# Kernel tuning notes

Hardware: AMD Instinct MI355X
Metric: run time of the kernel (lower is better)

The kernel has to match this reference:

```python
import jax, jax.numpy as jnp
from jax import lax
import numpy as np

D_MODEL = 1024
BATCH = 32
SEQ = 2048
DEPTH = 2
DEC_BATCH = 4
DEC_SEQ = 4096

GRID_W = 64
ATTN_HEADS = 8
ATTN_HEAD_DIM = 64
ATTN_WIDTH = ATTN_HEADS * ATTN_HEAD_DIM
WIN_ROWS = 8
WIN_COLS = 16
QBLK_COLS = 16
KBLK_COLS = QBLK_COLS + WIN_COLS
N_CBLK = GRID_W // QBLK_COLS
SSM_HEADS = 8
SSM_HEAD_DIM = 64
SSM_WIDTH = SSM_HEADS * SSM_HEAD_DIM
SSM_GROUPS = 2
SSM_STATE = 128
CONV_W = 5
CONV_DIM = SSM_WIDTH + 2 * SSM_GROUPS * SSM_STATE
CHUNK = 128
D_MIX = ATTN_WIDTH + SSM_WIDTH
D_IN_PROJ = 3 * ATTN_WIDTH + SSM_WIDTH + CONV_DIM + 2 * SSM_HEADS
SPLITS = [ATTN_WIDTH, 2 * ATTN_WIDTH, 3 * ATTN_WIDTH, 3 * ATTN_WIDTH + SSM_WIDTH,
          3 * ATTN_WIDTH + SSM_WIDTH + CONV_DIM]
D_FF = 2816
ALPHA = (2 * DEPTH) ** 0.25
BETA = (8 * DEPTH) ** -0.25
LN_EPS = 1e-5
RMS_EPS = 1e-6


def layer_norm(x, g, b):
    x32 = x.astype(jnp.float32)
    mu = jnp.mean(x32, axis=-1, keepdims=True)
    xc = x32 - mu
    var = jnp.mean(xc * xc, axis=-1, keepdims=True)
    y = xc * lax.rsqrt(var + LN_EPS) * g.astype(jnp.float32) + b.astype(jnp.float32)
    return y.astype(x.dtype)


def rms_norm(x, g):
    x32 = x.astype(jnp.float32)
    y = x32 * lax.rsqrt(jnp.mean(x32 * x32, axis=-1, keepdims=True) + RMS_EPS)
    return y * g.astype(jnp.float32)


def swiglu_ffn(x, w_gate, w_up, w_down):
    return (jax.nn.silu(x @ w_gate) * (x @ w_up)) @ w_down


def neighbourhood_attention(q, k, v, rpb):
    bsz, t, h, dh = q.shape
    rows = t // GRID_W
    kr = min(WIN_ROWS, rows)
    qcol = np.arange(GRID_W).reshape(N_CBLK, QBLK_COLS)
    kstart = np.clip(np.arange(N_CBLK) * QBLK_COLS - WIN_COLS // 2, 0, GRID_W - KBLK_COLS)
    kcol = kstart[:, None] + np.arange(KBLK_COLS)
    cstart = np.clip(qcol - WIN_COLS // 2, 0, GRID_W - WIN_COLS)
    col_valid = (kcol[:, None, :] >= cstart[:, :, None]) & (kcol[:, None, :] < cstart[:, :, None] + WIN_COLS)
    col_off = np.clip(kcol[:, None, :] - qcol[:, :, None] + WIN_COLS - 1, 0, 2 * WIN_COLS - 2)
    rpb_cols = jnp.where(col_valid, rpb[:, :, col_off].astype(jnp.float32), -jnp.inf)

    qg = q.reshape(bsz, rows, N_CBLK, QBLK_COLS, h, dh)
    kg_cols = k.reshape(bsz, rows, GRID_W, h, dh)[:, :, kcol]
    vg_cols = v.reshape(bsz, rows, GRID_W, h, dh)[:, :, kcol]

    def row_block(r):
        rs = jnp.clip(r - kr // 2, 0, rows - kr)
        k_blk = lax.dynamic_slice_in_dim(kg_cols, rs, kr, axis=1)
        v_blk = lax.dynamic_slice_in_dim(vg_cols, rs, kr, axis=1)
        q_blk = lax.dynamic_index_in_dim(qg, r, axis=1, keepdims=False)
        row_off = rs + jnp.arange(kr) - r + (WIN_ROWS - 1)
        bias = jnp.take(rpb_cols, row_off, axis=1).transpose(0, 2, 3, 1, 4)
        s = jnp.einsum('bjqhd,brjkhd->bhjqrk', q_blk, k_blk).astype(jnp.float32) + bias[None]
        p = jax.nn.softmax(s.reshape(s.shape[:4] + (kr * KBLK_COLS,)), axis=-1).reshape(s.shape)
        o = jnp.einsum('bhjqrk,brjkhd->bjqhd', p.astype(v.dtype), v_blk)
        return o.reshape(bsz, GRID_W, h, dh)

    out = lax.map(row_block, jnp.arange(rows))
    return jnp.moveaxis(out, 0, 1).reshape(bsz, t, h * dh)


def ssd_chunked(x, dt, a, b_mat, c_mat):
    bsz, t, h, p = x.shape
    g, n = b_mat.shape[2], b_mat.shape[3]
    e = h // g
    nc = t // CHUNK
    xd = (x.astype(jnp.float32) * dt[..., None]).reshape(bsz, nc, CHUNK, g, e, p)
    la = (dt * a).reshape(bsz, nc, CHUNK, g, e).transpose(0, 3, 4, 1, 2)
    a_cum = jnp.cumsum(la, axis=-1)
    bc = b_mat.astype(jnp.float32).reshape(bsz, nc, CHUNK, g, n)
    cc = c_mat.astype(jnp.float32).reshape(bsz, nc, CHUNK, g, n)
    cb = jnp.einsum('bclgn,bcsgn->bgcls', cc, bc)
    seg = a_cum[..., :, None] - a_cum[..., None, :]
    causal = np.tril(np.ones((CHUNK, CHUNK), dtype=bool))
    decay = jnp.exp(jnp.where(causal, seg, -jnp.inf))
    y_diag = jnp.einsum('bgcls,bgecls,bcsgep->bclgep', cb, decay, xd)
    decay_states = jnp.exp(a_cum[..., -1:] - a_cum)
    states = jnp.einsum('bclgn,bgecl,bclgep->bcgepn', bc, decay_states, xd)
    chunk_decay = jnp.exp(a_cum[..., -1])

    def step(hstate, inp):
        st, dec = inp
        return hstate * dec[..., None, None] + st, hstate

    _, prev = lax.scan(step, jnp.zeros_like(states[:, 0]),
                       (jnp.moveaxis(states, 1, 0), jnp.moveaxis(chunk_decay, 3, 0)))
    prev = jnp.moveaxis(prev, 0, 1)
    y_off = jnp.einsum('bclgn,bcgepn,bgecl->bclgep', cc, prev, jnp.exp(a_cum))
    return (y_diag + y_off).reshape(bsz, t, h, p)


def dwconv_centred(u, w, b):
    c = u.shape[-1]
    out = lax.conv_general_dilated(u, w[:, None, :].astype(u.dtype), window_strides=(1,),
                                   padding=[(CONV_W // 2, CONV_W // 2)],
                                   dimension_numbers=('NWC', 'WIO', 'NWC'), feature_group_count=c)
    return out + b


def ssd_mixer(z, xbc, dt_raw, conv_w, conv_b, dt_bias, a_log, d_skip, norm_g):
    bsz, t = z.shape[:2]
    xbc = jax.nn.silu(dwconv_centred(xbc, conv_w, conv_b))
    xs = xbc[..., :SSM_WIDTH].reshape(bsz, t, SSM_HEADS, SSM_HEAD_DIM)
    bm = xbc[..., SSM_WIDTH:SSM_WIDTH + SSM_GROUPS * SSM_STATE].reshape(bsz, t, SSM_GROUPS, SSM_STATE)
    cm = xbc[..., SSM_WIDTH + SSM_GROUPS * SSM_STATE:].reshape(bsz, t, SSM_GROUPS, SSM_STATE)
    dt = jax.nn.softplus(dt_raw.astype(jnp.float32).reshape(bsz, t, 2, SSM_HEADS) + dt_bias.astype(jnp.float32))
    a = -jnp.exp(a_log.astype(jnp.float32))
    y_f = ssd_chunked(xs, dt[:, :, 0], a[0], bm, cm)
    y_b = ssd_chunked(xs[:, ::-1], dt[:, ::-1, 1], a[1], bm[:, ::-1], cm[:, ::-1])[:, ::-1]
    y = y_f + y_b + d_skip.astype(jnp.float32)[:, None] * xs.astype(jnp.float32)
    y = y.reshape(bsz, t, SSM_WIDTH)
    return rms_norm(y * jax.nn.silu(z.astype(jnp.float32)), norm_g).astype(z.dtype)


def hybrid_mixer(x, w_in, conv_w, conv_b, dt_bias, a_log, d_skip, ssm_norm_g, attn_norm_g, rpb, w_out):
    bsz, t, _ = x.shape
    proj = x @ w_in
    q, k, v, z, xbc, dt_raw = jnp.split(proj, SPLITS, axis=-1)
    q = q.reshape(bsz, t, ATTN_HEADS, ATTN_HEAD_DIM) * (ATTN_HEAD_DIM ** -0.5)
    k = k.reshape(bsz, t, ATTN_HEADS, ATTN_HEAD_DIM)
    v = v.reshape(bsz, t, ATTN_HEADS, ATTN_HEAD_DIM)
    attn = rms_norm(neighbourhood_attention(q, k, v, rpb), attn_norm_g).astype(x.dtype)
    ssm = ssd_mixer(z, xbc, dt_raw, conv_w, conv_b, dt_bias, a_log, d_skip, ssm_norm_g)
    return jnp.concatenate([attn, ssm], axis=-1) @ w_out


def setup_inputs(seed: int = 0) -> dict:
    key = jax.random.key(seed)
    ks = jax.random.split(key, 26)
    nrm = lambda k, shape, s: jax.random.normal(k, shape, jnp.float32) * s
    dt0 = jnp.exp(jax.random.uniform(ks[10], (DEPTH, 2, SSM_HEADS), jnp.float32,
                                     minval=float(np.log(1e-3)), maxval=float(np.log(1e-1))))
    return {
        "x_prompt": nrm(ks[0], (BATCH, SEQ, D_MODEL), 1.0),
        "x_sample": nrm(ks[1], (DEC_BATCH, DEC_SEQ, D_MODEL), 1.0),
        "ffn1_w_gate": nrm(ks[2], (DEPTH, D_MODEL, D_FF), D_MODEL ** -0.5),
        "ffn1_w_up": nrm(ks[3], (DEPTH, D_MODEL, D_FF), D_MODEL ** -0.5),
        "ffn1_w_down": nrm(ks[4], (DEPTH, D_FF, D_MODEL), BETA * D_FF ** -0.5),
        "ln1_g": 1.0 + nrm(ks[5], (DEPTH, D_MODEL), 0.02),
        "ln1_b": nrm(ks[6], (DEPTH, D_MODEL), 0.02),
        "w_in": nrm(ks[7], (DEPTH, D_MODEL, D_IN_PROJ), D_MODEL ** -0.5),
        "conv_w": nrm(ks[8], (DEPTH, CONV_W, CONV_DIM), CONV_W ** -0.5),
        "conv_b": nrm(ks[9], (DEPTH, CONV_DIM), 0.01),
        "dt_bias": dt0 + jnp.log(-jnp.expm1(-dt0)),
        "a_log": jnp.log(jax.random.uniform(ks[11], (DEPTH, 2, SSM_HEADS), jnp.float32, minval=1.0, maxval=16.0)),
        "d_skip": 1.0 + nrm(ks[12], (DEPTH, SSM_HEADS), 0.02),
        "ssm_norm_g": 1.0 + nrm(ks[13], (DEPTH, SSM_WIDTH), 0.02),
        "attn_norm_g": 1.0 + nrm(ks[14], (DEPTH, ATTN_WIDTH), 0.02),
        "rpb": nrm(ks[15], (DEPTH, ATTN_HEADS, 2 * WIN_ROWS - 1, 2 * WIN_COLS - 1), 0.1),
        "w_out": nrm(ks[16], (DEPTH, D_MIX, D_MODEL), BETA * D_MIX ** -0.5),
        "ln2_g": 1.0 + nrm(ks[17], (DEPTH, D_MODEL), 0.02),
        "ln2_b": nrm(ks[18], (DEPTH, D_MODEL), 0.02),
        "ffn2_w_gate": nrm(ks[19], (DEPTH, D_MODEL, D_FF), D_MODEL ** -0.5),
        "ffn2_w_up": nrm(ks[20], (DEPTH, D_MODEL, D_FF), D_MODEL ** -0.5),
        "ffn2_w_down": nrm(ks[21], (DEPTH, D_FF, D_MODEL), BETA * D_FF ** -0.5),
        "ln3_g": 1.0 + nrm(ks[22], (DEPTH, D_MODEL), 0.02),
        "ln3_b": nrm(ks[23], (DEPTH, D_MODEL), 0.02),
    }


def reference(x_prompt, x_sample, ffn1_w_gate, ffn1_w_up, ffn1_w_down, ln1_g, ln1_b, w_in, conv_w, conv_b,
              dt_bias, a_log, d_skip, ssm_norm_g, attn_norm_g, rpb, w_out, ln2_g, ln2_b,
              ffn2_w_gate, ffn2_w_up, ffn2_w_down, ln3_g, ln3_b):
    def trunk(x):
        for l in range(DEPTH):
            x = layer_norm(ALPHA * x + 0.5 * swiglu_ffn(x, ffn1_w_gate[l], ffn1_w_up[l], ffn1_w_down[l]),
                           ln1_g[l], ln1_b[l])
            mix = hybrid_mixer(x, w_in[l], conv_w[l], conv_b[l], dt_bias[l], a_log[l], d_skip[l],
                               ssm_norm_g[l], attn_norm_g[l], rpb[l], w_out[l])
            x = layer_norm(ALPHA * x + mix, ln2_g[l], ln2_b[l])
            x = layer_norm(ALPHA * x + 0.5 * swiglu_ffn(x, ffn2_w_gate[l], ffn2_w_up[l], ffn2_w_down[l]),
                           ln3_g[l], ln3_b[l])
        return x

    y_prompt = trunk(x_prompt)
    y_sample = trunk(x_sample)
    return (y_prompt, y_sample)
```

## Files before the change

kernel.hip:

```cpp
#include <hip/hip_runtime.h>
#include <hip/hip_cooperative_groups.h>
#include <cstdio>
#include <cstdint>
namespace cg = cooperative_groups;
namespace pg8 {
#define PG8_LAS __attribute__((address_space(3)))
typedef unsigned short bf16_t;
typedef short bf16x8 __attribute__((ext_vector_type(8)));
typedef float f32x4 __attribute__((ext_vector_type(4)));
typedef unsigned u32x4 __attribute__((ext_vector_type(4)));
constexpr int BM = 256, BK = 64, HALF = 128, HTB = HALF * BK * 2  , STAGE_BYTES = 8 * HTB, NXCD = 8, WGM = 8;

__host__ __device__ __forceinline__ int lds_byte(int r, int c) { const int st = (r >> 4) * 2 + (c >> 5), rr = r & 15, cc = c & 31, ob = rr * 64 + cc * 2; return st * 1024 + (ob ^ (((ob >> 9) & 1) << 5)); }
__host__ __device__ __forceinline__ void stage_rc(int b, int& R, int& C) { const int st = b / 1024, sb = b % 1024, swz = sb ^ (((sb >> 9) & 1) << 5); R = (st >> 1) * 16 + swz / 64; C = (st & 1) * 32 + (swz % 64) / 2; }
__host__ __device__ __forceinline__ int perm32(int rho) { const int n = rho >> 4, i = rho & 15; return 8 * (i >> 2) + 4 * n + (i & 3); }

struct Unit { int pm, pn; };
struct Gemm { const bf16_t* A; const bf16_t* Bt; int M, N, K; };

struct StaticOrder {
    int nM, nN, nwg, G, c;
    __host__ __device__ void init(int M, int N, int G_, int c_) { nM = M / BM; nN = N / BM; nwg = nM * nN; G = G_; c = c_; }
    __host__ __device__ bool next(int i, Unit& u) const {
        const long L = (long)i * G + c; if (L >= nwg) return false;
// ... 496 lines not shown
#pragma unroll
        for (int i = 0; i < 4; ++i) { const float pz = __builtin_amdgcn_exp2f(sacc[kt][i] - mx); sacc[kt][i] = pz; l += pz; } }
    l += __shfl_xor(l, 16); l += __shfl_xor(l, 32);
    f32x4 o[4];
#pragma unroll
    for (int dt = 0; dt < 4; ++dt) o[dt] = (f32x4){0.f, 0.f, 0.f, 0.f};
    const LAS unsigned char* vb = lds + hh * VHEAD + (kstart + 4 * fq + ((lane & 15) >> 2)) * VPITCH + 8 * (lane & 3);
#pragma unroll
    for (int ks = 0; ks < 8; ++ks) {
        u32x4 pw; pw.x = pkbf(sacc[2 * ks][0], sacc[2 * ks][1]); pw.y = pkbf(sacc[2 * ks][2], sacc[2 * ks][3]); pw.z = pkbf(sacc[2 * ks + 1][0], sacc[2 * ks + 1][1]); pw.w = pkbf(sacc[2 * ks + 1][2], sacc[2 * ks + 1][3]);
        const bf16x8v pf = __builtin_bit_cast(bf16x8v, pw);
#pragma unroll
        for (int dt = 0; dt < 4; ++dt) {
            const s16x4v lo = __builtin_amdgcn_ds_read_tr16_b64_v4i16((LAS s16x4v*)(vb + ks * 64 * VPITCH + 32 * dt));
            const s16x4v hi = __builtin_amdgcn_ds_read_tr16_b64_v4i16((LAS s16x4v*)(vb + (ks * 64 + 16) * VPITCH + 32 * dt));
            const bf16x8v vf = __builtin_shufflevector(lo, hi, 0, 1, 2, 3, 4, 5, 6, 7);
            o[dt] = MFMA16(vf, pf, o[dt]); } }
    const float inv = 1.f / l; float ssq = 0.f;
#pragma unroll
    for (int dt = 0; dt < 4; ++dt) { o[dt] = o[dt] * inv; ssq += (o[dt][0] * o[dt][0] + o[dt][1] * o[dt][1]) + (o[dt][2] * o[dt][2] + o[dt][3] * o[dt][3]); }
    ssq += __shfl_xor(ssq, 16); ssq += __shfl_xor(ssq, 32);
    if (fq == 0) atomicAdd(SSQA + qtok, ssq);
#pragma unroll
    for (int dt = 0; dt < 4; ++dt) { const f32x4 gv = *(const f32x4*)(gattn + h * 64 + 16 * dt + 4 * fq); const f32x4 ov = o[dt] * gv;
        u32x2 w; w.x = pkbf(ov[0], ov[1]); w.y = pkbf(ov[2], ov[3]); *(u32x2*)(MIX + (size_t)qtok * 1024 + h * 64 + 16 * dt + 4 * fq) = w; }
}

typedef float f32x16 __attribute__((ext_vector_type(16)));
#define MFMA32(a, b, c) __builtin_amdgcn_mfma_f32_32x32x16_bf16((a), (b), (c), 0, 0, 0)
constexpr float LOG2E = 1.4426950408889634f;
constexpr int TPITCH = 272;
__device__ __forceinline__ void conv_item(int it, const bf16* RAW, const float* DTraw, const float* cw, const float* cb, const float* dt_bias, const float* a_log,
                                          bf16* XT, bf16* BT, bf16* BTOK, bf16* CTOK, float* CUM, float* DTA, float* WST, LAS unsigned char* lds, int tid, int wave, int lane) {
    const int ck = it >> 3, sl = it & 7, m0 = ck * 128; int s0, T; seq_of_row(m0, s0, T); const int tl0 = m0 - s0;
    const int cg = tid & 15, tg = tid >> 4, c0 = 128 * sl + 8 * cg;
    float x[8][8];
#pragma unroll
    for (int i = 0; i < 8; ++i) { const int tt = tl0 + 4 * tg - 2 + i; u32x4 v = {0u, 0u, 0u, 0u};
        if (tt >= 0 && tt < T) v = *(const u32x4*)(RAW + (size_t)(s0 + tt) * 1024 + c0);
        x[i][0] = bf_lo(v.x); x[i][1] = bf_hi(v.x); x[i][2] = bf_lo(v.y); x[i][3] = bf_hi(v.y); x[i][4] = bf_lo(v.z); x[i][5] = bf_hi(v.z); x[i][6] = bf_lo(v.w); x[i][7] = bf_hi(v.w); }
    float o[4][8];
    { const f32x4 b0 = *(const f32x4*)(cb + c0), b1 = *(const f32x4*)(cb + c0 + 4);
#pragma unroll
      for (int tk = 0; tk < 4; ++tk) { o[tk][0] = b0[0]; o[tk][1] = b0[1]; o[tk][2] = b0[2]; o[tk][3] = b0[3]; o[tk][4] = b1[0]; o[tk][5] = b1[1]; o[tk][6] = b1[2]; o[tk][7] = b1[3]; }
#pragma unroll
      for (int j = 0; j < 5; ++j) { const f32x4 w0 = *(const f32x4*)(cw + j * 1024 + c0), w1 = *(const f32x4*)(cw + j * 1024 + c0 + 4);
#pragma unroll
          for (int tk = 0; tk < 4; ++tk) { o[tk][0] += x[tk + j][0] * w0[0]; o[tk][1] += x[tk + j][1] * w0[1]; o[tk][2] += x[tk + j][2] * w0[2]; o[tk][3] += x[tk + j][3] * w0[3];
              o[tk][4] += x[tk + j][4] * w1[0]; o[tk][5] += x[tk + j][5] * w1[1]; o[tk][6] += x[tk + j][6] * w1[2]; o[tk][7] += x[tk + j][7] * w1[3]; } }
#pragma unroll
      for (int tk = 0; tk < 4; ++tk)
#pragma unroll
          for (int e = 0; e < 8; ++e) o[tk][e] = silu_f(o[tk][e]); }
    __syncthreads();
    if (sl >= 4) { bf16* dst = (sl < 6 ? BTOK : CTOK) + (size_t)(m0 + 4 * tg) * 256 + 128 * (sl & 1) + 8 * cg;
#pragma unroll
        for (int tk = 0; tk < 4; ++tk) { u32x4 w; w.x = pkbf(o[tk][0], o[tk][1]); w.y = pkbf(o[tk][2], o[tk][3]); w.z = pkbf(o[tk][4], o[tk][5]); w.w = pkbf(o[tk][6], o[tk][7]); *(u32x4*)(dst + (size_t)tk * 256) = w; } }
    if (sl < 6) {
#pragma unroll
        for (int e = 0; e < 8; ++e) { u32x2 w; w.x = pkbf(o[0][e], o[1][e]); w.y = pkbf(o[2][e], o[3][e]); *(LAS u32x2*)(lds + (8 * cg + e) * TPITCH + 8 * tg) = w; }
        __syncthreads();
        bf16* dbase = sl < 4 ? XT + ((size_t)ck * 16 + 4 * sl) * 4096 : BT + ((size_t)ck * 8 + 4 * (sl - 4)) * 4096;
#pragma unroll
        for (int i = 0; i < 4; ++i) { const int r_ = tid & 31, pc = (tid >> 5) & 15;
            *(u32x4*)(dbase + (size_t)i * 4096 + (pc * 32 + r_) * 8) = *(const LAS u32x4*)(lds + (32 * i + r_) * TPITCH + 16 * pc); }
    }
    if (sl == 0) {
#pragma unroll
        for (int q = 0; q < 2; ++q) { const int sr = 2 * wave + q, dir = sr >> 3;
            const float a = -expf(a_log[sr]) * LOG2E, bias = dt_bias[sr];
            const float dt0 = softplus_f(DTraw[(size_t)(m0 + 2 * lane) * 16 + sr] + bias), dt1 = softplus_f(DTraw[(size_t)(m0 + 2 * lane + 1) * 16 + sr] + bias);
            const float v0 = dt0 * a, v1 = dt1 * a; float inc = v0 + v1;
#pragma unroll
            for (int ofs = 1; ofs < 64; ofs <<= 1) { const float t = __shfl_up(inc, ofs); if (lane >= ofs) inc += t; }
            const float excl = inc - (v0 + v1), total = __shfl(inc, 63);
            float c0_, c1_;
            if (dir == 0) { c0_ = excl + v0; c1_ = inc; } else { c0_ = total - excl; c1_ = total - excl - v0; }
            const float tot = total;
            const size_t off = ((size_t)ck * 16 + sr) * 128 + 2 * lane;
            *(pg8::f32x2e*)(CUM + off) = (pg8::f32x2e){c0_, c1_}; *(pg8::f32x2e*)(DTA + off) = (pg8::f32x2e){dt0, dt1};
            ((unsigned*)WST)[off >> 1] = pkbf(__builtin_amdgcn_exp2f(tot - c0_) * dt0, __builtin_amdgcn_exp2f(tot - c1_) * dt1); }
    }
}
struct S12Ops { bf16x8v bf[8]; u32x4 xr[8]; u32x4 w[8]; };
__device__ __forceinline__ void s12_load(S12Ops& o, int ck, int g, int h, int sr, int pt, int nt, int r, int hh, const bf16* XT, const bf16* BT, const bf16* WSTb) {
    const bf16* bp = BT + ((size_t)ck * 8 + 4 * g + nt) * 4096 + (hh * 32 + r) * 8;
    const bf16* xp = XT + ((size_t)ck * 16 + 2 * h + pt) * 4096 + (hh * 32 + r) * 8;
    const bf16* wp = WSTb + ((size_t)ck * 16 + sr) * 128 + 8 * hh;
#pragma unroll
    for (int kk = 0; kk < 8; ++kk) { o.bf[kk] = *(const bf16x8v*)(bp + kk * 512); o.xr[kk] = *(const u32x4*)(xp + kk * 512); o.w[kk] = *(const u32x4*)(wp + 16 * kk); }
}
__device__ __forceinline__ void s12_unit(int u, const bf16* XT, const bf16* BT, const float* CUM, const bf16* WSTb, bf16* PREV, int wave, int lane) {
    int b, h, dir, c0, nc;
    if (u < 64) { b = u >> 4; h = (u & 15) >> 1; dir = u & 1; c0 = 512 + b * 32; nc = 32; } else { const int v = u - 64; b = v >> 4; h = (v & 15) >> 1; dir = v & 1; c0 = b * 16; nc = 16; }
    const int g = h >> 2, sr = dir * 8 + h, pt = wave >> 2, nt = wave & 3, r = lane & 31, hh = lane >> 5;
    f32x16 prev;
#pragma unroll
    for (int i = 0; i < 16; ++i) prev[i] = 0.f;
    S12Ops cur; s12_load(cur, dir == 0 ? c0 : c0 + nc - 1, g, h, sr, pt, nt, r, hh, XT, BT, WSTb);
    for (int ci = 0; ci < nc; ++ci) { const int ck = dir == 0 ? c0 + ci : c0 + nc - 1 - ci;
        S12Ops nxt; { const int cin = ci + 1 < nc ? ci + 1 : ci; s12_load(nxt, dir == 0 ? c0 + cin : c0 + nc - 1 - cin, g, h, sr, pt, nt, r, hh, XT, BT, WSTb); }
        const float cd = __builtin_amdgcn_exp2f(CUM[((size_t)ck * 16 + sr) * 128 + (dir == 0 ? 127 : 0)]);
        bf16* pp = PREV + (((size_t)ck * 8 + h) * 2 + dir) * 8192 + pt * 4096 + r * 8 + 4 * hh;
#pragma unroll
        for (int q = 0; q < 4; ++q) { u32x2 w; w.x = pkbf(prev[4 * q], prev[4 * q + 1]); w.y = pkbf(prev[4 * q + 2], prev[4 * q + 3]);
            *(u32x2*)(pp + ((2 * nt + (q >> 1)) * 2 + (q & 1)) * 256) = w; }
        f32x16 st;
#pragma unroll
        for (int i = 0; i < 16; ++i) st[i] = 0.f;
#pragma unroll
        for (int kk = 0; kk < 8; ++kk) { const u32x4 xr = cur.xr[kk], wv = cur.w[kk];
            u32x4 xw; xw.x = pkbf(bf_lo(xr.x) * bf_lo(wv.x), bf_hi(xr.x) * bf_hi(wv.x)); xw.y = pkbf(bf_lo(xr.y) * bf_lo(wv.y), bf_hi(xr.y) * bf_hi(wv.y));
            xw.z = pkbf(bf_lo(xr.z) * bf_lo(wv.z), bf_hi(xr.z) * bf_hi(wv.z)); xw.w = pkbf(bf_lo(xr.w) * bf_lo(wv.w), bf_hi(xr.w) * bf_hi(wv.w));
            st = MFMA32(cur.bf[kk], __builtin_bit_cast(bf16x8v, xw), st); }
        prev = prev * cd + st;
        cur = nxt;
    }
}
constexpr int S3_BM = 0, S3_CM = 34816, S3_XT = 69632, S3_CUM = 139264, S3_DT = 143360;
__device__ __forceinline__ void s3_unit(int u, const bf16* XT, const bf16* BTOK, const bf16* CTOK, const float* CUM, const float* DTA, const bf16* PREV, const bf16* Zb, const float* d_skip, const float* gssm,
                                        bf16* MIX, float* SSQS, LAS unsigned char* lds, int tid, int wave, int lane_) {
    int lane = lane_; asm volatile("" : "+v"(lane));
    const int ck = u >> 1, g = u & 1, m0 = ck * 128;
    __syncthreads();
    { asm volatile("" : "+v"(tid));
      u32x4 vb[4], vc[4], vx[8];
#pragma unroll
      for (int i = 0; i < 4; ++i) { const int id = i * 512 + tid, row = id >> 4, pc = id & 15; vb[i] = *(const u32x4*)(BTOK + (size_t)(m0 + row) * 256 + 128 * g + 8 * pc); vc[i] = *(const u32x4*)(CTOK + (size_t)(m0 + row) * 256 + 128 * g + 8 * pc); }
#pragma unroll
      for (int i = 0; i < 8; ++i) { const int r_ = tid & 31, pc = (tid >> 5) & 15; vx[i] = *(const u32x4*)(XT + ((size_t)ck * 16 + 8 * g + i) * 4096 + (pc * 32 + r_) * 8); }
      const int a4 = tid & 255, hl_ = a4 >> 6, dr_ = (a4 >> 5) & 1, e4 = a4 & 31;
      const f32x4 vs = *(const f32x4*)((tid < 256 ? CUM : DTA) + ((size_t)ck * 16 + dr_ * 8 + 4 * g + hl_) * 128 + 4 * e4);
#pragma unroll
      for (int i = 0; i < 4; ++i) { const int id = i * 512 + tid, row = id >> 4, pc = id & 15; *(LAS u32x4*)(lds + S3_BM + row * TPITCH + 16 * pc) = vb[i]; *(LAS u32x4*)(lds + S3_CM + row * TPITCH + 16 * pc) = vc[i]; }
#pragma unroll
      for (int i = 0; i < 8; ++i) { const int r_ = tid & 31, pc = (tid >> 5) & 15; *(LAS u32x4*)(lds + S3_XT + (32 * i + r_) * TPITCH + 16 * pc) = vx[i]; }
      *(LAS f32x4*)(lds + (tid < 256 ? S3_CUM : S3_DT) + ((hl_ * 2 + dr_) * 128 + 4 * e4) * 4) = vs; }
    __syncthreads();
    const int hl = wave >> 1, half = wave & 1, h = 4 * g + hl, r = lane & 31, hh = lane >> 5;
    const float dskip = d_skip[h];
    const LAS float* cumf = (const LAS float*)(lds + S3_CUM) + (hl * 2) * 128; const LAS float* cumb = cumf + 128;
    const LAS float* dtf = (const LAS float*)(lds + S3_DT) + (hl * 2) * 128; const LAS float* dtb = dtf + 128;
    for (int lbi = 0; lbi < 2; ++lbi) { const int lb = 2 * half + lbi, l = 32 * lb + r;
        const float Af_l = cumf[l], Sb_l = cumb[l];
        bf16x8v cf[8];
#pragma unroll
        for (int kk = 0; kk < 8; ++kk) cf[kk] = *(const LAS bf16x8v*)(lds + S3_CM + l * TPITCH + 32 * kk + 16 * hh);
        f32x16 yacc[2];
#pragma unroll
        for (int pb = 0; pb < 2; ++pb)
#pragma unroll
            for (int i = 0; i < 16; ++i) yacc[pb][i] = 0.f;
#pragma unroll
        for (int sb = 0; sb < 4; ++sb) {
            f32x16 cbt;
#pragma unroll
            for (int i = 0; i < 16; ++i) cbt[i] = 0.f;
#pragma unroll
            for (int kk = 0; kk < 8; ++kk) { const bf16x8v bmf = *(const LAS bf16x8v*)(lds + S3_BM + (32 * sb + r) * TPITCH + 32 * kk + 16 * hh); cbt = MFMA32(bmf, cf[kk], cbt); }
#pragma unroll
            for (int q = 0; q < 4; ++q) { const int sbase = 32 * sb + 8 * q + 4 * hh;
                const f32x4 af = *(const LAS f32x4*)(cumf + sbase), sbv = *(const LAS f32x4*)(cumb + sbase), df = *(const LAS f32x4*)(dtf + sbase), db = *(const LAS f32x4*)(dtb + sbase);
#pragma unroll
                for (int e = 0; e < 4; ++e) { const int sidx = sbase + e;
                    const float fw = sidx <= l ? __builtin_amdgcn_exp2f(Af_l - af[e]) * df[e] : 0.f;
                    const float bw = sidx >= l ? __builtin_amdgcn_exp2f(Sb_l - sbv[e]) * db[e] : 0.f;
                    cbt[4 * q + e] = cbt[4 * q + e] * (fw + bw) + (sidx == l ? dskip : 0.f); } }
#pragma unroll
            for (int ks = 0; ks < 2; ++ks) {
                u32x4 gw_; gw_.x = pkbf(cbt[8 * ks], cbt[8 * ks + 1]); gw_.y = pkbf(cbt[8 * ks + 2], cbt[8 * ks + 3]); gw_.z = pkbf(cbt[8 * ks + 4], cbt[8 * ks + 5]); gw_.w = pkbf(cbt[8 * ks + 6], cbt[8 * ks + 7]);
                const bf16x8v gf = __builtin_bit_cast(bf16x8v, gw_);
#pragma unroll
                for (int pb = 0; pb < 2; ++pb) { const LAS unsigned char* xa = lds + S3_XT + (64 * hl + 32 * pb + r) * TPITCH + 2 * (32 * sb + 16 * ks + 4 * hh);
                    const s16x4v lo = *(const LAS s16x4v*)xa, hi = *(const LAS s16x4v*)(xa + 16);
                    yacc[pb] = MFMA32(__builtin_shufflevector(lo, hi, 0, 1, 2, 3, 4, 5, 6, 7), gf, yacc[pb]); } }
        }
#pragma unroll
        for (int dir = 0; dir < 2; ++dir) { const float el = __builtin_amdgcn_exp2f(dir == 0 ? Af_l : Sb_l);
#pragma unroll
            for (int pb = 0; pb < 2; ++pb) { f32x16 ua;
#pragma unroll
                for (int i = 0; i < 16; ++i) ua[i] = 0.f;
                const bf16* pp = PREV + (((size_t)ck * 8 + h) * 2 + dir) * 8192 + pb * 4096 + (hh * 32 + r) * 8;
#pragma unroll
                for (int kk = 0; kk < 8; ++kk) { const bf16x8v pf = *(const bf16x8v*)(pp + kk * 512); ua = MFMA32(pf, cf[kk], ua); }
                yacc[pb] = yacc[pb] + ua * el; } }
        const size_t mrow = (size_t)(m0 + l); float ssq = 0.f;
#pragma unroll
        for (int pb = 0; pb < 2; ++pb)
#pragma unroll
            for (int q = 0; q < 4; ++q) { const int pc = h * 64 + 32 * pb + 8 * q + 4 * hh; const u32x2 zv = *(const u32x2*)(Zb + mrow * 512 + pc); const f32x4 gv = *(const f32x4*)(gssm + pc);
                const float v0 = yacc[pb][4 * q] * silu_f(bf_lo(zv.x)), v1 = yacc[pb][4 * q + 1] * silu_f(bf_hi(zv.x)), v2 = yacc[pb][4 * q + 2] * silu_f(bf_lo(zv.y)), v3 = yacc[pb][4 * q + 3] * silu_f(bf_hi(zv.y));
                ssq += (v0 * v0 + v1 * v1) + (v2 * v2 + v3 * v3);
                u32x2 w; w.x = pkbf(v0 * gv[0], v1 * gv[1]); w.y = pkbf(v2 * gv[2], v3 * gv[3]); *(u32x2*)(MIX + mrow * 1024 + 512 + pc) = w; }
        ssq += __shfl_xor(ssq, 32);
        if (hh == 0) atomicAdd(SSQS + mrow, ssq);
    }
}

__device__ __forceinline__ void gate_norm_row(int m, int lane, const float* Y, const bf16* Z, const float* g, bf16* MIX) {
    const f32x4 y0 = *(const f32x4*)(Y + (size_t)m * 512 + 8 * lane), y1 = *(const f32x4*)(Y + (size_t)m * 512 + 8 * lane + 4);
    const u32x4 zv = *(const u32x4*)(Z + (size_t)m * 512 + 8 * lane);
    float v[8] = {y0[0] * silu_f(bf_lo(zv.x)), y0[1] * silu_f(bf_hi(zv.x)), y0[2] * silu_f(bf_lo(zv.y)), y0[3] * silu_f(bf_hi(zv.y)),
                  y1[0] * silu_f(bf_lo(zv.z)), y1[1] * silu_f(bf_hi(zv.z)), y1[2] * silu_f(bf_lo(zv.w)), y1[3] * silu_f(bf_hi(zv.w))};
    float ss = 0.f;
#pragma unroll
    for (int e = 0; e < 8; ++e) ss += v[e] * v[e];
    const float scl = 1.f / sqrtf(wave_sum(ss) * (1.f / 512.f) + RMS_EPS);
    const f32x4 g0 = *(const f32x4*)(g + 8 * lane), g1 = *(const f32x4*)(g + 8 * lane + 4);
    u32x4 w; w.x = pkbf(v[0] * scl * g0[0], v[1] * scl * g0[1]); w.y = pkbf(v[2] * scl * g0[2], v[3] * scl * g0[3]);
    w.z = pkbf(v[4] * scl * g1[0], v[5] * scl * g1[1]); w.w = pkbf(v[6] * scl * g1[2], v[7] * scl * g1[3]);
    *(u32x4*)(MIX + (size_t)m * 1024 + 512 + 8 * lane) = w;
}

#define XB_TMO      128
#define XB_XCNT(j)  (256  + 64 * (j))
#define XB_XSUB(j)  (1280 + 64 * (j))
#define XB_XGEN(j)  (2304 + 64 * (j))
#define XB_TOP      3328
#define XB_TOPGEN   3392
#define XCD_BAR_WORDS 3456
#define XB_SPIN_CAP (1u << 18)

__device__ __forceinline__ unsigned xb_ld(unsigned* p)              { return __hip_atomic_load(p, __ATOMIC_RELAXED, __HIP_MEMORY_SCOPE_AGENT); }
__device__ __forceinline__ unsigned xb_add(unsigned* p, unsigned v) { return __hip_atomic_fetch_add(p, v, __ATOMIC_RELAXED, __HIP_MEMORY_SCOPE_AGENT); }
__device__ __forceinline__ unsigned xb_xcc_id() { return (unsigned)__builtin_amdgcn_s_getreg((3 << 11) | 20) & 0xFu; }
#define XB_SPIN(cond, bar) do { unsigned _sp = 0; while (cond) { __builtin_amdgcn_s_sleep(1); \
    if ((++_sp & 255u) == 0u) { if (xb_ld(&(bar)[XB_TMO])) break; if (_sp > XB_SPIN_CAP) { atomicAdd(&(bar)[XB_TMO], 1u); break; } } } } while (0)

struct XcdBarrier {
    unsigned* bar; unsigned x;
    volatile LAS unsigned* st;
};

__device__ __forceinline__ XcdBarrier xcd_barrier_post(unsigned* bar, volatile LAS unsigned* st) {
    XcdBarrier b; b.bar = bar; b.x = xb_xcc_id(); b.st = st;
    if (threadIdx.x == 0) (void)xb_add(&bar[XB_XCNT(b.x)], 1u);
    return b;
}
__device__ __forceinline__ void xcd_barrier_complete(unsigned* bar, unsigned x, unsigned& nloc, unsigned& nx) {
    const unsigned G = gridDim.x * gridDim.y * gridDim.z;
    unsigned sum, cnt, mine, sp = 0u;
    for (;;) {
        sum = 0u; cnt = 0u; mine = 0u;
#pragma unroll
        for (unsigned j = 0; j < 16; ++j) { const unsigned c = xb_ld(&bar[XB_XCNT(j)]); sum += c; cnt += (c > 0u) ? 1u : 0u; mine = (j == x) ? c : mine; }
        if (sum == G) break;
        __builtin_amdgcn_s_sleep(1);
        if ((++sp & 255u) == 0u) { if (xb_ld(&bar[XB_TMO])) break; if (sp > XB_SPIN_CAP) { atomicAdd(&bar[XB_TMO], 1u); break; } }
    }
    nloc = mine > 0u ? mine : 1u; nx = cnt > 0u ? cnt : 1u;
}

__device__ __forceinline__ void xcd_barrier(const XcdBarrier& b) {
    asm volatile("s_waitcnt vmcnt(0)" ::: "memory");
    __syncthreads();
    if (threadIdx.x == 0) {
        unsigned* bar = b.bar;
        __builtin_amdgcn_s_waitcnt(0);
        unsigned nloc = b.st[0], nx = b.st[1];
        if (nloc == 0u) { xcd_barrier_complete(bar, b.x, nloc, nx); b.st[0] = nloc; b.st[1] = nx; }
        const unsigned old = xb_add(&bar[XB_XSUB(b.x)], 1u);
        const unsigned gen = old / nloc;
        if (old + 1u == (gen + 1u) * nloc) {
            __builtin_amdgcn_fence(__ATOMIC_RELEASE, "agent");
            asm volatile("s_waitcnt vmcnt(0)" ::: "memory");
            const unsigned og = xb_add(&bar[XB_TOP], 1u);
            const unsigned tg = og / nx;
            if (og + 1u == (tg + 1u) * nx) xb_add(&bar[XB_TOPGEN], 1u);
            else XB_SPIN(xb_ld(&bar[XB_TOPGEN]) == tg, bar);
            __builtin_amdgcn_fence(__ATOMIC_ACQUIRE, "agent");
            xb_add(&bar[XB_XGEN(b.x)], 1u);
            asm volatile("s_waitcnt vmcnt(0)" ::: "memory");
        } else {
            XB_SPIN(xb_ld(&bar[XB_XGEN(b.x)]) == gen, bar);
            __builtin_amdgcn_fence(__ATOMIC_ACQUIRE, "agent");
            asm volatile("s_waitcnt vmcnt(0)" ::: "memory");
        }
    }
    __syncthreads();
}

#define FRESH_IDS() int tid = threadIdx.x; asm volatile("" : "+v"(tid)); int G = gridDim.x, bx = blockIdx.x; asm volatile("" : "+s"(G), "+s"(bx)); \
    const int lane = tid & 63, wave = __builtin_amdgcn_readfirstlane(tid >> 6), gw = bx * NWAVES + wave, NGW = G * NWAVES; (void)gw; (void)lane; (void)NGW; \
    unsigned char* ws = KWS(); float* out = KOUT(); (void)out; \
    bf16* XB = (bf16*)(ws + WS_XB); bf16* Hb = (bf16*)(ws + WS_H); bf16* QKV = (bf16*)(ws + WS_QKV); bf16* Zb = (bf16*)(ws + WS_Z); bf16* RAW = (bf16*)(ws + WS_RAW); \
    float* Yb = (float*)(ws + WS_Y); float* DTb = (float*)(ws + WS_DT); (void)XB; (void)Hb; (void)QKV; (void)Zb; (void)RAW; (void)Yb; (void)DTb
template <int l> __device__ __forceinline__ void layer_body(LAS unsigned char* lds, const XcdBarrier& xb) {
        { FRESH_IDS(); pg8::Gemm g{XB, (const bf16*)(ws + WS_W + (size_t)l * W_LAYER + OW_GU1), M, NGU, D}; pg8::StaticOrder S; S.init(M, NGU, (int)gridDim.x, (int)blockIdx.x); pg8::EpiSwiGLU E{Hb, FF};
          pg8::gemm_phase<pg8::EpiSwiGLU, pg8::StaticOrder, true, true>(lds, g, S, E); }
        xcd_barrier(xb);
        { FRESH_IDS(); pg8::Gemm g{Hb, (const bf16*)(ws + WS_W + (size_t)l * W_LAYER + OW_D1), M, D, FF}; pg8::StaticOrder S; S.init(M, D, (int)gridDim.x, (int)blockIdx.x);
          pg8::EpiResidBf E{XB, 0.5f};
          pg8::gemm_phase<pg8::EpiResidBf, pg8::StaticOrder, true, true>(lds, g, S, E); }
        xcd_barrier(xb);
        { FRESH_IDS(); const float* g_ = KIN(5) + l * D; const float* b_ = KIN(6) + l * D;
          for (int m = gw; m < M; m += NGW) ln_row_bf(XB + (size_t)m * D, nullptr, g_, b_, lane);
          const f32x4 z4 = {0.f, 0.f, 0.f, 0.f};
          f32x4* sz = (f32x4*)(ws + WS_SSQ); for (int i = bx * NT + tid; i < 2 * M / 4; i += G * NT) sz[i] = z4; }
        xcd_barrier(xb);
        { FRESH_IDS(); pg8::Gemm g{XB, (const bf16*)(ws + WS_W + (size_t)l * W_LAYER + OW_IN), M, NIN, D}; pg8::StaticOrder S; S.init(M, NIN, (int)gridDim.x, (int)blockIdx.x); pg8::EpiProj E{QKV, Zb, RAW, DTb};
          pg8::gemm_phase<pg8::EpiProj, pg8::StaticOrder, true, true>(lds, g, S, E); }
        xcd_barrier(xb);
#ifndef MIXREP
#define MIXREP 1
#endif
        for (int rep = 0; rep < MIXREP; ++rep) {
        if (rep > 0) { { FRESH_IDS(); const f32x4 z4 = {0.f, 0.f, 0.f, 0.f}; f32x4* sz = (f32x4*)(ws + WS_SSQ); for (int i = bx * NT + tid; i < 2 * M / 4; i += G * NT) sz[i] = z4; } xcd_barrier(xb); }
        { FRESH_IDS();
          for (int it = bx; it < 640 * 8; it += G)
              conv_item(it, RAW, DTb, KIN(8) + (size_t)l * 5 * 1024, KIN(9) + l * 1024, KIN(10) + l * 16, KIN(11) + l * 16, (bf16*)(ws + WS_XT), (bf16*)(ws + WS_BT), (bf16*)(ws + WS_BTOK), (bf16*)(ws + WS_CTOK),
                        (float*)(ws + WS_CUM), (float*)(ws + WS_DTA), (float*)(ws + WS_WST), lds, tid, wave, lane);
          { const int per = (5120 + G - 1) / G; const int u0 = bx * per, u1 = min(u0 + per, 5120);
            for (int u = u0; u < u1; ++u) attn_fast_unit(u, QKV, (const float*)(ws + WS_TB) + (size_t)l * 8 * 4 * 15 * 512, KIN(14) + l * 512, (bf16*)out, (float*)(ws + WS_SSQ), lds, tid, wave, lane); } }
        xcd_barrier(xb);
        { FRESH_IDS();
          for (int i = 0; i < 3; ++i) { int u = bx + i * G; if (G == 256 && i == 2) u = (bx >= 64 && bx < 128) ? 512 + bx - 64 : 576; if (u >= 576) break;
              s12_unit(u, (const bf16*)(ws + WS_XT), (const bf16*)(ws + WS_BT), (const float*)(ws + WS_CUM), (const bf16*)(ws + WS_WST), (bf16*)(ws + WS_PREV), wave, lane); } }
        xcd_barrier(xb);
        { FRESH_IDS();
          for (int u = bx; u < 1280; u += G)
              s3_unit(u, (const bf16*)(ws + WS_XT), (const bf16*)(ws + WS_BTOK), (const bf16*)(ws + WS_CTOK), (const float*)(ws + WS_CUM), (const float*)(ws + WS_DTA), (const bf16*)(ws + WS_PREV), Zb,
                      KIN(12) + l * 8, KIN(13) + l * 512, (bf16*)out, (float*)(ws + WS_SSQ) + M, lds, tid, wave, lane); }
        xcd_barrier(xb);
        }
        { FRESH_IDS(); const float* ssq = (const float*)(ws + WS_SSQ);
          for (int m = gw; m < M; m += NGW) { const float sa = 1.f / sqrtf(ssq[m] * (1.f / 512.f) + RMS_EPS), ss = 1.f / sqrtf(ssq[M + m] * (1.f / 512.f) + RMS_EPS);
              u32x4* rowp = (u32x4*)((bf16*)out + (size_t)m * 1024) + lane;
#pragma unroll
              for (int hf = 0; hf < 2; ++hf) { const float f = hf ? ss : sa; u32x4 v = rowp[64 * hf];
                  v.x = pkbf(bf_lo(v.x) * f, bf_hi(v.x) * f); v.y = pkbf(bf_lo(v.y) * f, bf_hi(v.y) * f); v.z = pkbf(bf_lo(v.z) * f, bf_hi(v.z) * f); v.w = pkbf(bf_lo(v.w) * f, bf_hi(v.w) * f); rowp[64 * hf] = v; } } }
        xcd_barrier(xb);
        { FRESH_IDS(); pg8::Gemm g{(const bf16*)out, (const bf16*)(ws + WS_W + (size_t)l * W_LAYER + OW_OUT), M, D, D}; pg8::StaticOrder S; S.init(M, D, (int)gridDim.x, (int)blockIdx.x); pg8::EpiResidBf E{XB, 1.0f};
          pg8::gemm_phase<pg8::EpiResidBf, pg8::StaticOrder, true, true>(lds, g, S, E); }
        xcd_barrier(xb);
        { FRESH_IDS(); const float* g_ = KIN(17) + l * D; const float* b_ = KIN(18) + l * D;
          for (int m = gw; m < M; m += NGW) ln_row_bf(XB + (size_t)m * D, nullptr, g_, b_, lane); }
        xcd_barrier(xb);
        { FRESH_IDS(); pg8::Gemm g{XB, (const bf16*)(ws + WS_W + (size_t)l * W_LAYER + OW_GU2), M, NGU, D}; pg8::StaticOrder S; S.init(M, NGU, (int)gridDim.x, (int)blockIdx.x); pg8::EpiSwiGLU E{Hb, FF};
          pg8::gemm_phase<pg8::EpiSwiGLU, pg8::StaticOrder, true, true>(lds, g, S, E); }
        xcd_barrier(xb);
        { FRESH_IDS(); pg8::Gemm g{Hb, (const bf16*)(ws + WS_W + (size_t)l * W_LAYER + OW_D2), M, D, FF}; pg8::StaticOrder S; S.init(M, D, (int)gridDim.x, (int)blockIdx.x); pg8::EpiResidBf E{XB, 0.5f};
          pg8::gemm_phase<pg8::EpiResidBf, pg8::StaticOrder, true, true>(lds, g, S, E); }
        xcd_barrier(xb);
        { FRESH_IDS(); const float* g_ = KIN(22) + l * D; const float* b_ = KIN(23) + l * D;
          for (int m = gw; m < M; m += NGW) ln_row_bf(XB + (size_t)m * D, l == 1 ? out + (size_t)m * D : nullptr, g_, b_, lane); }
        if (l == 0) xcd_barrier(xb);
}

__global__ void __launch_bounds__(NT, 2) fwd_mega(Params P) {
    extern __shared__ __attribute__((aligned(16))) unsigned char lds_raw[];
    LAS unsigned char* lds = (LAS unsigned char*)lds_raw;
    cg::grid_group grid = cg::this_grid();
    volatile LAS unsigned* bst = (volatile LAS unsigned*)(lds + LDS_BYTES - 64);
    if (threadIdx.x < 2) bst[threadIdx.x] = 0u;
    __syncthreads();
    const XcdBarrier xb = xcd_barrier_post((unsigned*)KWS(), bst);
    { FRESH_IDS(); LAS float* scr = (LAS float*)(lds + wave * 16384);
      for (int it = gw; it < 2 * IT_LAYER; it += NGW) prologue_item(ws, it, scr, lane);
      { float* TBw = (float*)(ws + WS_TB);
        for (int i = bx * NT + tid; i < 2 * 8 * 4 * 15 * 512; i += G * NT) { const int kc = i & 31, q = (i >> 5) & 15; int t = i >> 9; const int ro = t % 15; t /= 15; const int j = t & 3; t >>= 2; const int h = t & 7, l = t >> 3;
            const int kstart = j == 0 ? 0 : (j == 1 ? 8 : (j == 2 ? 24 : 32)), qcol = 16 * j + q, kcol = kstart + kc, cst = min(max(qcol - 8, 0), 48);
            const bool valid = kcol >= cst && kcol < cst + 16;
            TBw[i] = valid ? 1.4426950408889634f * KIN(15)[((l * 8 + h) * 15 + ro) * 31 + (kcol - qcol + 15)] : -INFINITY; } }
      for (int m = gw; m < M; m += NGW) { const float* src = m < MPROMPT ? KIN(0) + (size_t)m * D : KIN(1) + (size_t)(m - MPROMPT) * D; row_to_bf16(src, XB + (size_t)m * D, lane); } }
    grid.sync();

    layer_body<0>(lds, xb);
    layer_body<1>(lds, xb);
}

extern "C" void kernel_launch(void* const* d_in, const int* in_sizes, int n_in, void* d_out, int out_size, void* d_ws, size_t ws_size, hipStream_t stream) {
    static int grid_blocks = 0;
    if (grid_blocks == 0) {
        if (n_in != 24 || out_size != M * D || ws_size < WS_END) { fprintf(stderr, "kernel_launch: unexpected shapes (n_in %d out %d ws %zu)\n", n_in, out_size, ws_size); grid_blocks = -1; return; }
        int dev = 0, cus = 0, per_cu = 0;
        (void)hipGetDevice(&dev); (void)hipDeviceGetAttribute(&cus, hipDeviceAttributeMultiprocessorCount, dev);
        if (hipFuncSetAttribute((const void*)fwd_mega, hipFuncAttributeMaxDynamicSharedMemorySize, LDS_BYTES) != hipSuccess) { fprintf(stderr, "kernel_launch: hipFuncSetAttribute failed\n"); grid_blocks = -1; return; }
        if (hipOccupancyMaxActiveBlocksPerMultiprocessor(&per_cu, (const void*)fwd_mega, NT, LDS_BYTES) != hipSuccess || per_cu < 1) { fprintf(stderr, "kernel_launch: occupancy query gave %d\n", per_cu); per_cu = 1; }
        (void)hipGetLastError();
        grid_blocks = cus * per_cu;
    }
    if (grid_blocks < 0) return;
    if (hipMemsetAsync(d_ws, 0, 65536, stream) != hipSuccess) { fprintf(stderr, "kernel_launch: memset of the barrier words failed\n"); return; }
    Params p{};
    for (int i = 0; i < 24; ++i) p.in[i] = (const float*)d_in[i];
    p.out = (float*)d_out; p.ws = (unsigned char*)d_ws;
    void* args[] = {&p};
    hipError_t e = hipLaunchCooperativeKernel((const void*)fwd_mega, dim3(grid_blocks), dim3(NT), args, LDS_BYTES, stream);
    if (e != hipSuccess) fprintf(stderr, "cooperative launch failed: %s (grid %d)\n", hipGetErrorString(e), grid_blocks);
}
```

Baseline: 9.286 ms.

## Split SSD state-passing units across half-workgroups and prefetch PREV/Z in chunk output

The SSD inter-chunk state scan now gives each half of a workgroup (4 waves) its own stream. Each wave handles both p-tiles of a head, so twice as many scan streams run concurrently and the shared B and W loads are reused across the two tiles. The explicit next-chunk software prefetch is dropped in favour of in-loop loads. In the chunk output stage, the PREV state tiles and Z gate values are loaded into registers early to hide global latency, and the inner sb loop is no longer unrolled to limit register pressure. This raises register use and drops the cross-iteration prefetch in the serial scan.

```diff
diff --git a/kernel.hip b/kernel.hip
--- a/kernel.hip
+++ b/kernel.hip
@@ -602,39 +602,38 @@
             ((unsigned*)WST)[off >> 1] = pkbf(__builtin_amdgcn_exp2f(tot - c0_) * dt0, __builtin_amdgcn_exp2f(tot - c1_) * dt1); }
     }
 }
-struct S12Ops { bf16x8v bf[8]; u32x4 xr[8]; u32x4 w[8]; };
-__device__ __forceinline__ void s12_load(S12Ops& o, int ck, int g, int h, int sr, int pt, int nt, int r, int hh, const bf16* XT, const bf16* BT, const bf16* WSTb) {
-    const bf16* bp = BT + ((size_t)ck * 8 + 4 * g + nt) * 4096 + (hh * 32 + r) * 8;
-    const bf16* xp = XT + ((size_t)ck * 16 + 2 * h + pt) * 4096 + (hh * 32 + r) * 8;
-    const bf16* wp = WSTb + ((size_t)ck * 16 + sr) * 128 + 8 * hh;
-#pragma unroll
-    for (int kk = 0; kk < 8; ++kk) { o.bf[kk] = *(const bf16x8v*)(bp + kk * 512); o.xr[kk] = *(const u32x4*)(xp + kk * 512); o.w[kk] = *(const u32x4*)(wp + 16 * kk); }
-}
-__device__ __forceinline__ void s12_unit(int u, const bf16* XT, const bf16* BT, const float* CUM, const bf16* WSTb, bf16* PREV, int wave, int lane) {
+__device__ __forceinline__ void s12_unit(int u, const bf16* XT, const bf16* BT, const float* CUM, const bf16* WSTb, bf16* PREV, int nt, int lane) {
     int b, h, dir, c0, nc;
     if (u < 64) { b = u >> 4; h = (u & 15) >> 1; dir = u & 1; c0 = 512 + b * 32; nc = 32; } else { const int v = u - 64; b = v >> 4; h = (v & 15) >> 1; dir = v & 1; c0 = b * 16; nc = 16; }
-    const int g = h >> 2, sr = dir * 8 + h, pt = wave >> 2, nt = wave & 3, r = lane & 31, hh = lane >> 5;
-    f32x16 prev;
-#pragma unroll
-    for (int i = 0; i < 16; ++i) prev[i] = 0.f;
-    S12Ops cur; s12_load(cur, dir == 0 ? c0 : c0 + nc - 1, g, h, sr, pt, nt, r, hh, XT, BT, WSTb);
+    const int g = h >> 2, sr = dir * 8 + h, r = lane & 31, hh = lane >> 5;
+    f32x16 prev[2];
+#pragma unroll
+    for (int pt = 0; pt < 2; ++pt)
+#pragma unroll
+        for (int i = 0; i < 16; ++i) prev[pt][i] = 0.f;
     for (int ci = 0; ci < nc; ++ci) { const int ck = dir == 0 ? c0 + ci : c0 + nc - 1 - ci;
-        S12Ops nxt; { const int cin = ci + 1 < nc ? ci + 1 : ci; s12_load(nxt, dir == 0 ? c0 + cin : c0 + nc - 1 - cin, g, h, sr, pt, nt, r, hh, XT, BT, WSTb); }
+        const bf16* bp = BT + ((size_t)ck * 8 + 4 * g + nt) * 4096 + (hh * 32 + r) * 8;
+        const bf16* xp = XT + ((size_t)ck * 16 + 2 * h) * 4096 + (hh * 32 + r) * 8;
+        const bf16* wp = WSTb + ((size_t)ck * 16 + sr) * 128 + 8 * hh;
+        bf16x8v bf[8]; u32x4 xr[2][8], wv[8];
+#pragma unroll
+        for (int kk = 0; kk < 8; ++kk) { bf[kk] = *(const bf16x8v*)(bp + kk * 512); xr[0][kk] = *(const u32x4*)(xp + kk * 512); xr[1][kk] = *(const u32x4*)(xp + 4096 + kk * 512); wv[kk] = *(const u32x4*)(wp + 16 * kk); }
         const float cd = __builtin_amdgcn_exp2f(CUM[((size_t)ck * 16 + sr) * 128 + (dir == 0 ? 127 : 0)]);
-        bf16* pp = PREV + (((size_t)ck * 8 + h) * 2 + dir) * 8192 + pt * 4096 + r * 8 + 4 * hh;
-#pragma unroll
-        for (int q = 0; q < 4; ++q) { u32x2 w; w.x = pkbf(prev[4 * q], prev[4 * q + 1]); w.y = pkbf(prev[4 * q + 2], prev[4 * q + 3]);
-            *(u32x2*)(pp + ((2 * nt + (q >> 1)) * 2 + (q & 1)) * 256) = w; }
-        f32x16 st;
-#pragma unroll
-        for (int i = 0; i < 16; ++i) st[i] = 0.f;
-#pragma unroll
-        for (int kk = 0; kk < 8; ++kk) { const u32x4 xr = cur.xr[kk], wv = cur.w[kk];
-            u32x4 xw; xw.x = pkbf(bf_lo(xr.x) * bf_lo(wv.x), bf_hi(xr.x) * bf_hi(wv.x)); xw.y = pkbf(bf_lo(xr.y) * bf_lo(wv.y), bf_hi(xr.y) * bf_hi(wv.y));
-            xw.z = pkbf(bf_lo(xr.z) * bf_lo(wv.z), bf_hi(xr.z) * bf_hi(wv.z)); xw.w = pkbf(bf_lo(xr.w) * bf_lo(wv.w), bf_hi(xr.w) * bf_hi(wv.w));
-            st = MFMA32(cur.bf[kk], __builtin_bit_cast(bf16x8v, xw), st); }
-        prev = prev * cd + st;
-        cur = nxt;
+#pragma unroll
+        for (int pt = 0; pt < 2; ++pt) {
+            bf16* pp = PREV + (((size_t)ck * 8 + h) * 2 + dir) * 8192 + pt * 4096 + r * 8 + 4 * hh;
+#pragma unroll
+            for (int q = 0; q < 4; ++q) { u32x2 w; w.x = pkbf(prev[pt][4 * q], prev[pt][4 * q + 1]); w.y = pkbf(prev[pt][4 * q + 2], prev[pt][4 * q + 3]);
+                *(u32x2*)(pp + ((2 * nt + (q >> 1)) * 2 + (q & 1)) * 256) = w; }
+            f32x16 st;
+#pragma unroll
+            for (int i = 0; i < 16; ++i) st[i] = 0.f;
+#pragma unroll
+            for (int kk = 0; kk < 8; ++kk) { const u32x4 x_ = xr[pt][kk], w_ = wv[kk];
+                u32x4 xw; xw.x = pkbf(bf_lo(x_.x) * bf_lo(w_.x), bf_hi(x_.x) * bf_hi(w_.x)); xw.y = pkbf(bf_lo(x_.y) * bf_lo(w_.y), bf_hi(x_.y) * bf_hi(w_.y));
+                xw.z = pkbf(bf_lo(x_.z) * bf_lo(w_.z), bf_hi(x_.z) * bf_hi(w_.z)); xw.w = pkbf(bf_lo(x_.w) * bf_lo(w_.w), bf_hi(x_.w) * bf_hi(w_.w));
+                st = MFMA32(bf[kk], __builtin_bit_cast(bf16x8v, xw), st); }
+            prev[pt] = prev[pt] * cd + st; }
     }
 }
 constexpr int S3_BM = 0, S3_CM = 34816, S3_XT = 69632, S3_CUM = 139264, S3_DT = 143360;
@@ -663,6 +662,16 @@
     const LAS float* dtf = (const LAS float*)(lds + S3_DT) + (hl * 2) * 128; const LAS float* dtb = dtf + 128;
     for (int lbi = 0; lbi < 2; ++lbi) { const int lb = 2 * half + lbi, l = 32 * lb + r;
         const float Af_l = cumf[l], Sb_l = cumb[l];
+        const size_t mrow = (size_t)(m0 + l);
+        bf16x8v pf0[2][8], pf1[2][8]; u32x2 zq[2][4];
+#pragma unroll
+        for (int pb = 0; pb < 2; ++pb) { const bf16* pp = PREV + (((size_t)ck * 8 + h) * 2 + 0) * 8192 + pb * 4096 + (hh * 32 + r) * 8;
+#pragma unroll
+            for (int kk = 0; kk < 8; ++kk) pf0[pb][kk] = *(const bf16x8v*)(pp + kk * 512); }
+#pragma unroll
+        for (int pb = 0; pb < 2; ++pb)
+#pragma unroll
+            for (int q = 0; q < 4; ++q) zq[pb][q] = *(const u32x2*)(Zb + mrow * 512 + h * 64 + 32 * pb + 8 * q + 4 * hh);
         bf16x8v cf[8];
 #pragma unroll
         for (int kk = 0; kk < 8; ++kk) cf[kk] = *(const LAS bf16x8v*)(lds + S3_CM + l * TPITCH + 32 * kk + 16 * hh);
@@ -671,7 +680,7 @@
         for (int pb = 0; pb < 2; ++pb)
 #pragma unroll
             for (int i = 0; i < 16; ++i) yacc[pb][i] = 0.f;
-#pragma unroll
+#pragma unroll 1
         for (int sb = 0; sb < 4; ++sb) {
             f32x16 cbt;
 #pragma unroll
@@ -696,20 +705,23 @@
                     yacc[pb] = MFMA32(__builtin_shufflevector(lo, hi, 0, 1, 2, 3, 4, 5, 6, 7), gf, yacc[pb]); } }
         }
 #pragma unroll
+        for (int pb = 0; pb < 2; ++pb) { const bf16* pp = PREV + (((size_t)ck * 8 + h) * 2 + 1) * 8192 + pb * 4096 + (hh * 32 + r) * 8;
+#pragma unroll
+            for (int kk = 0; kk < 8; ++kk) pf1[pb][kk] = *(const bf16x8v*)(pp + kk * 512); }
+#pragma unroll
         for (int dir = 0; dir < 2; ++dir) { const float el = __builtin_amdgcn_exp2f(dir == 0 ? Af_l : Sb_l);
 #pragma unroll
             for (int pb = 0; pb < 2; ++pb) { f32x16 ua;
 #pragma unroll
                 for (int i = 0; i < 16; ++i) ua[i] = 0.f;
-                const bf16* pp = PREV + (((size_t)ck * 8 + h) * 2 + dir) * 8192 + pb * 4096 + (hh * 32 + r) * 8;
-#pragma unroll
-                for (int kk = 0; kk < 8; ++kk) { const bf16x8v pf = *(const bf16x8v*)(pp + kk * 512); ua = MFMA32(pf, cf[kk], ua); }
+#pragma unroll
+                for (int kk = 0; kk < 8; ++kk) ua = MFMA32(dir == 0 ? pf0[pb][kk] : pf1[pb][kk], cf[kk], ua);
                 yacc[pb] = yacc[pb] + ua * el; } }
-        const size_t mrow = (size_t)(m0 + l); float ssq = 0.f;
+        float ssq = 0.f;
 #pragma unroll
         for (int pb = 0; pb < 2; ++pb)
 #pragma unroll
-            for (int q = 0; q < 4; ++q) { const int pc = h * 64 + 32 * pb + 8 * q + 4 * hh; const u32x2 zv = *(const u32x2*)(Zb + mrow * 512 + pc); const f32x4 gv = *(const f32x4*)(gssm + pc);
+            for (int q = 0; q < 4; ++q) { const int pc = h * 64 + 32 * pb + 8 * q + 4 * hh; const u32x2 zv = zq[pb][q]; const f32x4 gv = *(const f32x4*)(gssm + pc);
                 const float v0 = yacc[pb][4 * q] * silu_f(bf_lo(zv.x)), v1 = yacc[pb][4 * q + 1] * silu_f(bf_hi(zv.x)), v2 = yacc[pb][4 * q + 2] * silu_f(bf_lo(zv.y)), v3 = yacc[pb][4 * q + 3] * silu_f(bf_hi(zv.y));
                 ssq += (v0 * v0 + v1 * v1) + (v2 * v2 + v3 * v3);
                 u32x2 w; w.x = pkbf(v0 * gv[0], v1 * gv[1]); w.y = pkbf(v2 * gv[2], v3 * gv[3]); *(u32x2*)(MIX + mrow * 1024 + 512 + pc) = w; }
@@ -835,8 +847,10 @@
             for (int u = u0; u < u1; ++u) attn_fast_unit(u, QKV, (const float*)(ws + WS_TB) + (size_t)l * 8 * 4 * 15 * 512, KIN(14) + l * 512, (bf16*)out, (float*)(ws + WS_SSQ), lds, tid, wave, lane); } }
         xcd_barrier(xb);
         { FRESH_IDS();
-          for (int i = 0; i < 3; ++i) { int u = bx + i * G; if (G == 256 && i == 2) u = (bx >= 64 && bx < 128) ? 512 + bx - 64 : 576; if (u >= 576) break;
-              s12_unit(u, (const bf16*)(ws + WS_XT), (const bf16*)(ws + WS_BT), (const float*)(ws + WS_CUM), (const bf16*)(ws + WS_WST), (bf16*)(ws + WS_PREV), wave, lane); } }
+          { const int strm = bx * 2 + (wave >> 2), nstr = 2 * G;
+            if (nstr == 512) { s12_unit(strm, (const bf16*)(ws + WS_XT), (const bf16*)(ws + WS_BT), (const float*)(ws + WS_CUM), (const bf16*)(ws + WS_WST), (bf16*)(ws + WS_PREV), wave & 3, lane);
+                if (strm >= 64 && strm < 128) s12_unit(448 + strm, (const bf16*)(ws + WS_XT), (const bf16*)(ws + WS_BT), (const float*)(ws + WS_CUM), (const bf16*)(ws + WS_WST), (bf16*)(ws + WS_PREV), wave & 3, lane); }
+            else for (int u = strm; u < 576; u += nstr) s12_unit(u, (const bf16*)(ws + WS_XT), (const bf16*)(ws + WS_BT), (const float*)(ws + WS_CUM), (const bf16*)(ws + WS_WST), (bf16*)(ws + WS_PREV), wave & 3, lane); } }
         xcd_barrier(xb);
         { FRESH_IDS();
           for (int u = bx; u < 1280; u += G)
```

Result: no change. 9.175 ms (-1.2%).
